# Kernel tuning notes

Measured on AMD Instinct MI355X. Metric: run time of the kernel, lower is better.

Reference implementation:

```python
import math
import jax
import jax.numpy as jnp
from jax import lax

D_MODEL = 1024
BATCH = 8
SEQ = 2048
DEPTH = 4

PLE_DIM = 256
MIX_WIDTH = 256
N_BRANCH = 4
S5_WIDTH = MIX_WIDTH
S5_GROUP = 16
S5_GROUPS = S5_WIDTH // S5_GROUP
S5_STATE = 64
MLA_HEADS = 4
MLA_NOPE = 64
MLA_ROPE = 32
MLA_V = 64
MLA_Q_LORA = 192
MLA_KV_LORA = 128
Q_BLOCK = 128
HG_HEADS = 4
HG_K = 64
HG_V = 64
HG_CHUNK = 16
RET_HEADS = 4
RET_K = 64
RET_V = 64
RET_CHUNK = 64
D_FF = 3584
N_EXPERTS = 8
TOP_K = 2
D_FF_EXPERT = 3584
MOE_BLOCK = 128
N_DENSE = (DEPTH + 1) // 2
N_MOE = DEPTH // 2
ROPE_BASE = 10000.0
EPS = 1e-5
NEG_INF = -1e30
ALPHA = (2 * DEPTH) ** 0.25
BETA = (8 * DEPTH) ** -0.25
IN_SPLITS = (S5_WIDTH, MLA_Q_LORA, MLA_KV_LORA, MLA_ROPE,
             HG_HEADS * HG_K, HG_HEADS * HG_K, HG_HEADS * HG_V, HG_HEADS * HG_V,
             RET_HEADS * RET_K, RET_HEADS * RET_K, RET_HEADS * RET_V, RET_HEADS * RET_V,
             N_BRANCH * D_MODEL)
D_IN = sum(IN_SPLITS)


def layer_norm(x, g, b):
    xf = x.astype(jnp.float32)
    mu = jnp.mean(xf, axis=-1, keepdims=True)
    var = jnp.mean(jnp.square(xf - mu), axis=-1, keepdims=True)
    return ((xf - mu) * lax.rsqrt(var + EPS) * g + b).astype(x.dtype)


def rms_norm(x, g):
    xf = x.astype(jnp.float32)
    return (xf * lax.rsqrt(jnp.mean(xf * xf, axis=-1, keepdims=True) + EPS) * g).astype(x.dtype)


def split_columns(h, sizes):
    out, start = [], 0
    for n in sizes:
        out.append(h[..., start:start + n])
        start += n
    return out


def rope_tables(positions, dim):
    half = dim // 2
    inv_freq = ROPE_BASE ** (-jnp.arange(half, dtype=jnp.float32) / half)
    ang = positions.astype(jnp.float32)[..., None] * inv_freq
    return jnp.cos(ang)[:, :, None, :], jnp.sin(ang)[:, :, None, :]


def apply_rope(x, cos, sin):
    half = x.shape[-1] // 2
    x1, x2 = x[..., :half], x[..., half:]
    return jnp.concatenate([x1 * cos - x2 * sin, x2 * cos + x1 * sin], axis=-1).astype(x.dtype)


def _complex_affine_combine(left, right):
    a1r, a1i, b1r, b1i = left
    a2r, a2i, b2r, b2i = right
    return (a2r * a1r - a2i * a1i, a2r * a1i + a2i * a1r,
            a2r * b1r - a2i * b1i + b2r, a2r * b1i + a2i * b1r + b2i)


def s5_mixer(u, a_re, a_im, log_dt, b_re, b_im, c_re, c_im, d_skip, w_glu):
    f32 = jnp.float32
    bsz, s, _ = u.shape
    uf = u.astype(f32)
    ug = uf.reshape(bsz, s, S5_GROUPS, S5_GROUP)
    dt = jnp.exp(log_dt.astype(f32))[:, None]
    lr, li = a_re.astype(f32), a_im.astype(f32)
    mag = jnp.exp(lr * dt)
    abar_re, abar_im = mag * jnp.cos(li * dt), mag * jnp.sin(li * dt)
    den = lr * lr + li * li
    num_re, num_im = abar_re - 1.0, abar_im
    coef_re = (num_re * lr + num_im * li) / den
    coef_im = (num_im * lr - num_re * li) / den
    br, bi = b_re.astype(f32), b_im.astype(f32)
    bbar_re = coef_re[..., None] * br - coef_im[..., None] * bi
    bbar_im = coef_re[..., None] * bi + coef_im[..., None] * br
    bu_re = jnp.einsum('bsgc,gpc->bsgp', ug, bbar_re)
    bu_im = jnp.einsum('bsgc,gpc->bsgp', ug, bbar_im)
    ar = jnp.broadcast_to(abar_re, bu_re.shape)
    ai = jnp.broadcast_to(abar_im, bu_re.shape)
    _, _, s_re, s_im = lax.associative_scan(_complex_affine_combine, (ar, ai, bu_re, bu_im), axis=1)
    y = (jnp.einsum('bsgp,gcp->bsgc', s_re, c_re.astype(f32))
         - jnp.einsum('bsgp,gcp->bsgc', s_im, c_im.astype(f32)))
    y = y.reshape(bsz, s, S5_WIDTH) + d_skip.astype(f32) * uf
    y = jax.nn.gelu(y)
    return (y * jax.nn.sigmoid(y @ w_glu.astype(f32))).astype(u.dtype)


def causal_mla_attention(q_nope, q_pe, k_nope, k_pe, v):
    bsz, s, h, _ = q_nope.shape
    nb = s // Q_BLOCK
    scale = (MLA_NOPE + MLA_ROPE) ** -0.5
    qn = q_nope.reshape(bsz, nb, Q_BLOCK, h, MLA_NOPE).swapaxes(0, 1)
    qp = q_pe.reshape(bsz, nb, Q_BLOCK, h, MLA_ROPE).swapaxes(0, 1)
    k_idx = jnp.arange(s)

    def one_block(args):
        blk, qn_b, qp_b = args
        sc = (jnp.einsum('bqhd,bkhd->bhqk', qn_b, k_nope)
              + jnp.einsum('bqhr,bkr->bhqk', qp_b, k_pe)).astype(jnp.float32) * scale
        q_idx = blk * Q_BLOCK + jnp.arange(Q_BLOCK)
        sc = jnp.where(k_idx[None, :] <= q_idx[:, None], sc, NEG_INF)
        w = jax.nn.softmax(sc, axis=-1).astype(v.dtype)
        return jnp.einsum('bhqk,bkhd->bqhd', w, v)

    out = lax.map(one_block, (jnp.arange(nb), qn, qp))
    return out.swapaxes(0, 1).reshape(bsz, s, h * MLA_V)


def mla_mixer(c_q, c_kv, k_rope, cos, sin, q_norm_g, kv_norm_g, w_uq, w_ukv):
    bsz, s, _ = c_q.shape
    q = (rms_norm(c_q, q_norm_g) @ w_uq).reshape(bsz, s, MLA_HEADS, MLA_NOPE + MLA_ROPE)
    q_nope, q_pe = q[..., :MLA_NOPE], apply_rope(q[..., MLA_NOPE:], cos, sin)
    kv = (rms_norm(c_kv, kv_norm_g) @ w_ukv).reshape(bsz, s, MLA_HEADS, MLA_NOPE + MLA_V)
    k_nope, v = kv[..., :MLA_NOPE], kv[..., MLA_NOPE:]
    k_pe = apply_rope(k_rope[:, :, None, :], cos, sin)[:, :, 0, :]
    return causal_mla_attention(q_nope, q_pe, k_nope, k_pe, v).astype(c_q.dtype)


def hgrn2_mixer(q, f, i_in, g, lb, norm_g):
    f32 = jnp.float32
    bsz, s, _ = q.shape
    n = s // HG_CHUNK
    lb = lb.astype(f32)
    ff = f.astype(f32)
    log_f = jnp.logaddexp(jnp.log(lb), jnp.log1p(-lb) + jax.nn.log_sigmoid(ff))
    k = (1.0 - lb) * jax.nn.sigmoid(-ff)
    qf = jax.nn.silu(q.astype(f32))

    def chunks(t, d):
        return t.reshape(bsz, n, HG_CHUNK, HG_HEADS, d).transpose(0, 3, 1, 2, 4)

    qc, kc, lfc = chunks(qf, HG_K), chunks(k, HG_K), chunks(log_f, HG_K)
    vc = chunks(i_in.astype(f32), HG_V)
    bcum = jnp.cumsum(lfc, axis=3)
    tri = jnp.tril(jnp.ones((HG_CHUNK, HG_CHUNK), dtype=bool))
    diff = bcum[..., :, None, :] - bcum[..., None, :, :]
    decay = jnp.exp(jnp.where(tri[:, :, None], diff, -jnp.inf))
    attn = jnp.einsum('bhntk,bhnsk,bhntsk->bhnts', qc, kc, decay)
    o_intra = jnp.einsum('bhnts,bhnsv->bhntv', attn, vc)
    b_last = bcum[..., -1:, :]
    kv_chunk = jnp.einsum('bhnck,bhncv->bhnkv', kc * jnp.exp(b_last - bcum), vc)
    chunk_decay = jnp.exp(b_last[..., 0, :])

    def step(state, inp):
        dec, kv = inp
        return dec[..., None] * state + kv, state

    init = jnp.zeros((bsz, HG_HEADS, HG_K, HG_V), f32)
    _, s_prev = lax.scan(step, init, (jnp.moveaxis(chunk_decay, 2, 0), jnp.moveaxis(kv_chunk, 2, 0)))
    s_prev = jnp.moveaxis(s_prev, 0, 2)
    o_inter = jnp.einsum('bhnck,bhnkv->bhncv', qc * jnp.exp(bcum), s_prev)
    o = (o_intra + o_inter).transpose(0, 2, 3, 1, 4).reshape(bsz, s, HG_HEADS, HG_V)
    o = rms_norm(o, norm_g.astype(f32).reshape(HG_HEADS, HG_V)).reshape(bsz, s, HG_HEADS * HG_V)
    return (o * jax.nn.silu(g.astype(f32))).astype(q.dtype)


def retention_mixer(q, k, v, g, cos, sin, gn_g, gn_b):
    f32 = jnp.float32
    bsz, s, _ = q.shape
    n = s // RET_CHUNK
    qh = apply_rope(q.astype(f32).reshape(bsz, s, RET_HEADS, RET_K), cos, sin) * RET_K ** -0.5
    kh = apply_rope(k.astype(f32).reshape(bsz, s, RET_HEADS, RET_K), cos, sin)
    vh = v.astype(f32).reshape(bsz, s, RET_HEADS, RET_V)

    def chunks(t):
        return t.reshape(bsz, n, RET_CHUNK, RET_HEADS, t.shape[-1]).transpose(0, 3, 1, 2, 4)

    qc, kc, vc = chunks(qh), chunks(kh), chunks(vh)
    log_gamma = jnp.log(1.0 - 2.0 ** (-5.0 - jnp.arange(RET_HEADS, dtype=f32)))
    t_idx = jnp.arange(RET_CHUNK, dtype=f32)
    rel = t_idx[:, None] - t_idx[None, :]
    dmat = jnp.where(rel >= 0, jnp.exp(jnp.maximum(rel, 0.0)[None] * log_gamma[:, None, None]), 0.0)
    scores = jnp.einsum('bhntd,bhnsd->bhnts', qc, kc) * dmat[None, :, None]
    o_intra = jnp.einsum('bhnts,bhnsv->bhntv', scores, vc)
    k_decay = jnp.exp((RET_CHUNK - 1 - t_idx)[None, :] * log_gamma[:, None])
    kv_chunk = jnp.einsum('bhnck,bhncv->bhnkv', kc * k_decay[None, :, None, :, None], vc)
    chunk_decay = jnp.exp(RET_CHUNK * log_gamma)[None, :, None, None]

    def step(state, kv):
        return chunk_decay * state + kv, state

    init = jnp.zeros((bsz, RET_HEADS, RET_K, RET_V), f32)
    _, s_prev = lax.scan(step, init, jnp.moveaxis(kv_chunk, 2, 0))
    s_prev = jnp.moveaxis(s_prev, 0, 2)
    q_decay = jnp.exp((t_idx + 1.0)[None, :] * log_gamma[:, None])
    o_inter = jnp.einsum('bhnck,bhnkv->bhncv', qc * q_decay[None, :, None, :, None], s_prev)
    o = (o_intra + o_inter).transpose(0, 2, 3, 1, 4).reshape(bsz, s, RET_HEADS, RET_V)
    o = layer_norm(o, gn_g.astype(f32).reshape(RET_HEADS, RET_V), gn_b.astype(f32).reshape(RET_HEADS, RET_V))
    return (jax.nn.silu(g.astype(f32)) * o.reshape(bsz, s, RET_HEADS * RET_V)).astype(q.dtype)


def swiglu(x, w_gate, w_up, w_down):
    return (jax.nn.silu(x @ w_gate) * (x @ w_up)) @ w_down


def moe_swiglu(x, w_router, w_gate, w_up, w_down):
    bsz, s, d = x.shape
    t = bsz * s
    xf = x.reshape(t, d)
# ... rest of the reference not shown
```

## Files before the change

kernel.hip:

```cpp
#include <hip/hip_runtime.h>
#include <cstdio>
#include <cstdint>

#ifndef MK_N_LAUNCHES
#define MK_N_LAUNCHES 1
#endif
#ifndef DUP_PHASE
#define DUP_PHASE -1
#endif
#define DUP_N 4
#ifndef DUP_VARIANT
#define DUP_VARIANT 0
#endif
#ifndef PHMASK
#define PHMASK 0xFFFF
#endif
#define PHON(k) (((PHMASK) >> (k)) & 1)
#ifndef ITMASK
#define ITMASK 15
#endif

#define LAS __attribute__((address_space(3)))
typedef unsigned short bf16_t;
typedef short bf16x8 __attribute__((ext_vector_type(8)));
typedef float f32x4 __attribute__((ext_vector_type(4)));
typedef float f32x2 __attribute__((ext_vector_type(2)));
typedef unsigned u32x4 __attribute__((ext_vector_type(4)));
typedef unsigned u32x2 __attribute__((ext_vector_type(2)));

constexpr int T = 16384, D = 1024, SEQ = 2048, NBATCH = 8, DEPTH = 4, DFF = 3584, NEXP = 8;
constexpr int HP = 6912;
constexpr int C_US5 = 0, C_CQ = 256, C_CKV = 512, C_KR = 640, C_HQ = 768, C_HF = 1024, C_HI = 1280, C_HG = 1536, C_RQ = 1792, C_RK = 2048, C_RV = 2304, C_RG = 2560, C_GATE = 2816;
constexpr float ALPHA = 1.6817928305074290f;
constexpr float EPS = 1e-5f;
constexpr float QSCALE = 0.10206207261596575f * 1.4426950408889634f;
constexpr int MOE_MAXT = 136;

constexpr size_t MiB = (size_t)1 << 20;
constexpr size_t WS_CTL = 0, CTL_BYTES = 1 * MiB;
constexpr size_t WS_WIN = 1 * MiB, WS_WB = 55 * MiB, WS_WO = 63 * MiB, WS_WPG = 71 * MiB, WS_WPP = 79 * MiB, WS_WFFU = 81 * MiB, WS_WFFD = 109 * MiB;
constexpr size_t WS_WMU = 123 * MiB, WS_WMD = 347 * MiB, WS_WUQ = 459 * MiB, WS_WUKV = 460 * MiB, WS_WGLU = 461 * MiB;
constexpr size_t WS_ROPEM = 462 * MiB, WS_ROPER = 464 * MiB, WS_S5P = 468 * MiB, WS_TOK = 469 * MiB;
constexpr size_t WS_XB = 470 * MiB, WS_PB = 502 * MiB, WS_PP = 534 * MiB, WS_PLE = 566 * MiB, WS_STAGE = 598 * MiB;
constexpr size_t WS_H = WS_STAGE, WS_Y = WS_STAGE + 216 * MiB, WS_S5PRE = WS_STAGE + 248 * MiB, WS_MIXB = WS_STAGE + 256 * MiB, WS_TMP = WS_STAGE + 288 * MiB;
constexpr size_t WS_Q = WS_STAGE + 288 * MiB, WS_K = WS_STAGE + 300 * MiB, WS_VT = WS_STAGE + 312 * MiB, WS_QR = WS_STAGE + 320 * MiB, WS_KR = WS_STAGE + 328 * MiB;
constexpr size_t WS_S5E = WS_STAGE + 336 * MiB, WS_S5C = WS_STAGE + 338 * MiB, WS_HGD = WS_STAGE + 340 * MiB, WS_HGE = WS_STAGE + 341 * MiB, WS_HGI = WS_STAGE + 357 * MiB;
constexpr size_t WS_RTE = WS_STAGE + 373 * MiB, WS_RTI = WS_STAGE + 389 * MiB;
constexpr size_t WS_HFF = WS_STAGE, WS_XG = WS_STAGE, WS_HM = WS_STAGE + 68 * MiB, WS_YM = WS_STAGE + 306 * MiB;
constexpr size_t WS_END = WS_STAGE + 405 * MiB;
constexpr size_t WS_X8 = 236 * MiB;
constexpr size_t S5P_ABAR = 0, S5P_BM = 64 * 1024, S5P_CM = 384 * 1024, S5P_LB = 704 * 1024;
constexpr size_t TOK_E = 0, TOK_POS = 128 * 1024, TOK_W = 256 * 1024, TOK_SLOT = 384 * 1024;
constexpr int CW_BAR = 4096, CW_MOE = 32768;

constexpr int LDS_BYTES = 160 * 1024;
constexpr int LDS_STAGE = 0;
constexpr int LDS_MISC = 128 * 1024;
constexpr int LDS_CTLW = 160 * 1024 - 64;

__device__ __forceinline__ float bf2f(bf16_t b) { return __uint_as_float(((unsigned)b) << 16); }
__device__ __forceinline__ unsigned cvt_pk_bf16(float lo, float hi) { unsigned r; asm volatile("v_cvt_pk_bf16_f32 %0, %1, %2" : "=v"(r) : "v"(lo), "v"(hi)); return r; }
__device__ __forceinline__ bf16_t f2bf(float f) { return (bf16_t)(cvt_pk_bf16(f, 0.f) & 0xffffu); }
__device__ __forceinline__ unsigned cvt4_fp8(float a, float b, float c, float d) { int w = 0; w = __builtin_amdgcn_cvt_pk_fp8_f32(a, b, w, false); w = __builtin_amdgcn_cvt_pk_fp8_f32(c, d, w, true); return (unsigned)w; }
__device__ __forceinline__ float sigmoidf_(float x) { return 1.0f / (1.0f + __expf(-x)); }
__device__ __forceinline__ float siluf_(float x) { return x / (1.0f + __expf(-x)); }
__device__ __forceinline__ float gelu_tanh(float v) { const float z = 0.7978845608028654f * (v + 0.044715f * v * v * v); const float th = 1.0f - 2.0f / (__expf(2.0f * z) + 1.0f); return 0.5f * v * (1.0f + th); }
__device__ __forceinline__ f32x4 mfma16(bf16x8 a, bf16x8 b, f32x4 c) { return __builtin_amdgcn_mfma_f32_16x16x32_bf16(a, b, c, 0, 0, 0); }
typedef int i32x8 __attribute__((ext_vector_type(8)));
typedef int i32x4 __attribute__((ext_vector_type(4)));
union Frag { bf16x8 v; unsigned u[4]; u32x2 d[2]; u32x4 q; unsigned short h[8]; };
#define WSYNC() asm volatile("s_waitcnt lgkmcnt(0)" ::: "memory")
#define VM_WAIT() asm volatile("s_waitcnt vmcnt(0)" ::: "memory")
__device__ __forceinline__ float wave_sum(float v) {
#pragma unroll
    for (int o = 1; o < 64; o <<= 1) v += __shfl_xor(v, o);
    return v;
}

namespace pg8 {
constexpr int BM = 256, BK = 64, HALF = 128, HTB = HALF * BK * 2, STAGE_BYTES = 8 * HTB, NXCD = 8, WGM = 8;
__host__ __device__ __forceinline__ int lds_byte(int r, int c) { const int st = (r >> 4) * 2 + (c >> 5), rr = r & 15, cc = c & 31, ob = rr * 64 + cc * 2; return st * 1024 + (ob ^ (((ob >> 9) & 1) << 5)); }
__host__ __device__ __forceinline__ void stage_rc(int b, int& R, int& C) { const int st = b / 1024, sb = b % 1024, swz = sb ^ (((sb >> 9) & 1) << 5); R = (st >> 1) * 16 + swz / 64; C = (st & 1) * 32 + (swz % 64) / 2; }
// ... 220 lines not shown
                        o[2 * j] = sigmoidf_(a) * plo; o[2 * j + 1] = sigmoidf_(b) * phi; }
                    u32x4 w; w.x = cvt_pk_bf16(o[0], o[1]); w.y = cvt_pk_bf16(o[2], o[3]); w.z = cvt_pk_bf16(o[4], o[5]); w.w = cvt_pk_bf16(o[6], o[7]);
                    *(u32x4*)(O + r * ldc + col0 + bj * HALF) = w; }
                if (m == 3) asm volatile("" ::: "memory"); }
    }
};
struct EpiBranch {
    static constexpr bool PERM = true, HALF_M = false, FP8 = false;
    const bf16_t* Hg; float* tmp; bf16_t* mixb;
    __device__ __forceinline__ void operator()(const Acc& acc, const Unit& u, int wr, int wc, int fr, int fq) const {
        const int n4 = u.pn >> 2, ct = u.pn & 3;
        const int row0 = u.pm * BM + wr * 64 + fr, col0 = ct * BM + wc * 32 + 8 * fq;
#pragma unroll
        for (int ai = 0; ai < 2; ++ai)
#pragma unroll
            for (int m = 0; m < 4; ++m) { const size_t r = (size_t)(row0 + ai * HALF + m * 16);
#pragma unroll
                for (int bj = 0; bj < 2; ++bj) { const int c = col0 + bj * HALF;
                    const u32x4 gv = *(const u32x4*)(Hg + r * HP + n4 * 1024 + c); const f32x4 v0 = acc[ai][bj][m][0], v1 = acc[ai][bj][m][1];
                    float o[8];
#pragma unroll
                    for (int j = 0; j < 4; ++j) { const unsigned gw = gv[j]; const float glo = __uint_as_float(gw << 16), ghi = __uint_as_float(gw & 0xffff0000u);
                        const float a = (j < 2) ? v0[2 * j] : v1[2 * j - 4], b = (j < 2) ? v0[2 * j + 1] : v1[2 * j - 3];
                        o[2 * j] = sigmoidf_(glo) * a; o[2 * j + 1] = sigmoidf_(ghi) * b; }
                    float* tp = tmp + r * 1024 + c;
                    if (n4 > 0) { const f32x4 p0 = *(const f32x4*)tp, p1 = *(const f32x4*)(tp + 4);
#pragma unroll
                        for (int j = 0; j < 4; ++j) { o[j] += p0[j]; o[4 + j] += p1[j]; } }
                    if (n4 < 3) { *(f32x4*)tp = (f32x4){o[0], o[1], o[2], o[3]}; *(f32x4*)(tp + 4) = (f32x4){o[4], o[5], o[6], o[7]}; }
                    else { u32x4 w; w.x = cvt_pk_bf16(o[0], o[1]); w.y = cvt_pk_bf16(o[2], o[3]); w.z = cvt_pk_bf16(o[4], o[5]); w.w = cvt_pk_bf16(o[6], o[7]); *(u32x4*)(mixb + r * 1024 + c) = w; } }
                if (m & 1) asm volatile("" ::: "memory"); }
    }
};
struct EpiBranchH {
    static constexpr bool PERM = true, HALF_M = true, FP8 = false;
    const bf16_t* Hg; bf16_t* mixb;
    __device__ __forceinline__ void operator()(Acc& acc, const Unit& u, int wr, int wc, int fr, int fq) const {
        const int n4 = u.pn >> 2, ct = u.pn & 3;
        const int row0 = u.pm * HALF + wr * 64 + fr, col0 = ct * BM + wc * 32 + 8 * fq;
#pragma unroll
        for (int m = 0; m < 4; ++m) { const size_t r = (size_t)(row0 + m * 16);
#pragma unroll
            for (int bj = 0; bj < 2; ++bj) { const int c = col0 + bj * HALF;
                const u32x4 gv = *(const u32x4*)(Hg + r * HP + n4 * 1024 + c);
                f32x4 g0, g1;
                g0[0] = sigmoidf_(__uint_as_float(gv.x << 16)); g0[1] = sigmoidf_(__uint_as_float(gv.x & 0xffff0000u)); g0[2] = sigmoidf_(__uint_as_float(gv.y << 16)); g0[3] = sigmoidf_(__uint_as_float(gv.y & 0xffff0000u));
                g1[0] = sigmoidf_(__uint_as_float(gv.z << 16)); g1[1] = sigmoidf_(__uint_as_float(gv.z & 0xffff0000u)); g1[2] = sigmoidf_(__uint_as_float(gv.w << 16)); g1[3] = sigmoidf_(__uint_as_float(gv.w & 0xffff0000u));
                const f32x4 p0 = g0 * acc[0][bj][m][0], p1 = g1 * acc[0][bj][m][1];
                if (n4 == 0) { acc[1][bj][m][0] = p0; acc[1][bj][m][1] = p1; } else { acc[1][bj][m][0] += p0; acc[1][bj][m][1] += p1; }
                if (n4 == 3) { const f32x4 o0 = acc[1][bj][m][0], o1 = acc[1][bj][m][1]; u32x4 w; w.x = cvt_pk_bf16(o0[0], o0[1]); w.y = cvt_pk_bf16(o0[2], o0[3]); w.z = cvt_pk_bf16(o1[0], o1[1]); w.w = cvt_pk_bf16(o1[2], o1[3]);
                    *(u32x4*)(mixb + r * 1024 + c) = w; } } }
    }
};
template <bool F8>
struct EpiResidT {
    static constexpr bool PERM = false, HALF_M = false, FP8 = F8;
    const float* base; float* out; const bf16_t* add; float sc;
    __device__ __forceinline__ void operator()(const Acc& acc, const Unit& u, int wr, int wc, int fr, int fq) const {
        const int row0 = u.pm * BM + wr * 64 + fr, col0 = u.pn * BM + wc * 32 + 4 * fq;
#pragma unroll
        for (int ai = 0; ai < 2; ++ai)
#pragma unroll
            for (int m = 0; m < 4; ++m) { const size_t off = (size_t)(row0 + ai * HALF + m * 16) * 1024 + col0;
#pragma unroll
                for (int bj = 0; bj < 2; ++bj)
#pragma unroll
                    for (int n = 0; n < 2; ++n) { const size_t o = off + bj * HALF + n * 16; const f32x4 bs = *(const f32x4*)(base + o); f32x4 v = bs * ALPHA + acc[ai][bj][m][n] * sc;
                        if (add) { const u32x2 av = *(const u32x2*)(add + o); v[0] += __uint_as_float(av.x << 16); v[1] += __uint_as_float(av.x & 0xffff0000u); v[2] += __uint_as_float(av.y << 16); v[3] += __uint_as_float(av.y & 0xffff0000u); }
                        *(f32x4*)(out + o) = v; }
                if (m & 1) asm volatile("" ::: "memory"); }
    }
};
typedef EpiResidT<false> EpiResid;
struct EpiQ {
    static constexpr bool PERM = false, HALF_M = false, FP8 = false;
    bf16_t* Qb; const float* ropeM; const LAS float* rs;
    __device__ __forceinline__ void operator()(const Acc& acc, const Unit& u, int wr, int wc, int fr, int fq) const {
#pragma unroll
        for (int bj = 0; bj < 2; ++bj) { const int gb = u.pn * BM + bj * HALF + wc * 32; if (gb >= 384) continue;
            const int hd = gb / 96, part = (gb % 96) / 32;
// ... 108 lines not shown
    return P;
}
#define IN_F(k) ((const float*)F.in[k])
#define WSP(T_, off) ((T_*)(F.ws + (off)))

__device__ __forceinline__ void tr_item(const float* W, int N, bf16_t* WT, int ldd, int drow0, int k0, int n0, const float* kscale, LAS float* scr, int lane) {
#pragma unroll 8
    for (int i = 0; i < 32; ++i) { const int kk = 2 * i + (lane >> 5); scr[kk * 33 + (lane & 31)] = W[(size_t)(k0 + kk) * N + n0 + (lane & 31)]; }
    WSYNC();
    const int c = lane & 7;
    float ks[8];
#pragma unroll
    for (int q = 0; q < 8; ++q) ks[q] = kscale ? kscale[k0 + 8 * c + q] : 1.0f;
#pragma unroll
    for (int j = 0; j < 4; ++j) { const int n = (lane >> 3) + 8 * j; const LAS float* s = scr + (8 * c) * 33 + n;
        u32x4 o; o.x = cvt_pk_bf16(s[0 * 33] * ks[0], s[1 * 33] * ks[1]); o.y = cvt_pk_bf16(s[2 * 33] * ks[2], s[3 * 33] * ks[3]); o.z = cvt_pk_bf16(s[4 * 33] * ks[4], s[5 * 33] * ks[5]); o.w = cvt_pk_bf16(s[6 * 33] * ks[6], s[7 * 33] * ks[7]);
        *(u32x4*)(WT + (size_t)(drow0 + n) * ldd + k0 + 8 * c) = o; }
    WSYNC();
}
__device__ __forceinline__ void tr_item8(const float* W, int N, unsigned char* WT, int ldd, int drow0, int k0, int n0, float scale, LAS float* scr, int lane) {
#pragma unroll 8
    for (int i = 0; i < 32; ++i) { const int kk = 2 * i + (lane >> 5); scr[kk * 33 + (lane & 31)] = W[(size_t)(k0 + kk) * N + n0 + (lane & 31)]; }
    WSYNC();
    const int c = lane & 3;
#pragma unroll
    for (int j = 0; j < 2; ++j) { const int n = (lane >> 2) + 16 * j; const LAS float* s = scr + (16 * c) * 33 + n;
        u32x4 o;
        o.x = cvt4_fp8(s[0 * 33] * scale, s[1 * 33] * scale, s[2 * 33] * scale, s[3 * 33] * scale); o.y = cvt4_fp8(s[4 * 33] * scale, s[5 * 33] * scale, s[6 * 33] * scale, s[7 * 33] * scale);
        o.z = cvt4_fp8(s[8 * 33] * scale, s[9 * 33] * scale, s[10 * 33] * scale, s[11 * 33] * scale); o.w = cvt4_fp8(s[12 * 33] * scale, s[13 * 33] * scale, s[14 * 33] * scale, s[15 * 33] * scale);
        *(u32x4*)(WT + (size_t)(drow0 + n) * ldd + k0 + 16 * c) = o; }
    WSYNC();
}
template <int MAP>
__device__ __forceinline__ bool tr_job8(int& r, const float* W, int batch, int K, int N, unsigned char* dst, size_t dstride, int ldd, float scale, LAS float* scr, int lane) {
    const int nkb = K / 64, nnb = N / 32, per = nkb * nnb, total = per * batch;
    if (r >= total) { r -= total; return false; }
    const int bi = r / per, q = r % per, kb = q / nnb, nb = q % nnb, n0 = nb * 32;
    int drow0;
    if (MAP == 0) drow0 = n0; else drow0 = (n0 >> 7) * 256 + (n0 & 127) + (MAP == 3 ? 128 : 0);
    tr_item8(W + (size_t)bi * K * N, N, dst + (size_t)bi * dstride, ldd, drow0, kb * 64, n0, scale, scr, lane);
    return true;
}
__device__ __forceinline__ int win_map(int n) {
    if (n < 448) return n;
    if (n < 576) return C_CKV + (n - 448);
    if (n < 608) return C_KR + (n - 576);
    return C_HQ + (n - 608);
}
template <int MAP>
__device__ __forceinline__ bool tr_job(int& r, const float* W, int batch, int K, int N, bf16_t* dst, size_t dstride, int ldd, const float* kscale, int ksstride, LAS float* scr, int lane) {
    const int nkb = K / 64, nnb = N / 32, per = nkb * nnb, total = per * batch;
    if (r >= total) { r -= total; return false; }
    const int bi = r / per, q = r % per, kb = q / nnb, nb = q % nnb, n0 = nb * 32;
    int drow0;
    if (MAP == 0) drow0 = n0; else if (MAP == 1) drow0 = win_map(n0); else drow0 = (n0 >> 7) * 256 + (n0 & 127) + (MAP == 3 ? 128 : 0);
    tr_item(W + (size_t)bi * K * N, N, dst + (size_t)bi * dstride, ldd, drow0, kb * 64, n0, kscale ? kscale + bi * ksstride : nullptr, scr, lane);
    return true;
}
__device__ __forceinline__ void p0_prologue(const Frame& F) {
    LAS float* scr = (LAS float*)(F.lds + LDS_STAGE + F.wave * 16384);
    const int lane = F.lane;
    constexpr int NITEMS = 4 * 16 * 211 + 4 * 4 * 8 + 4 * 3 * 12 + 4 * 2 * 16 + 16 * 4 * 32 + 4 * 16 * 32 + 2 * 2 * 16 * 112 + 2 * 56 * 32 + 2 * 16 * 16 * 112 + 16 * 56 * 32 + 4 * 16 * 32 + 4 * 4 * 32;
    for (int it = F.gw; it < NITEMS; it += F.NGW) {
        int r = it;
        if (tr_job8<2>(r, IN_F(29), 16, 1024, DFF, WSP(unsigned char, WS_WMU), (size_t)7168 * 1024, 1024, 64.0f, scr, lane)) continue;
        if (tr_job8<3>(r, IN_F(30), 16, 1024, DFF, WSP(unsigned char, WS_WMU), (size_t)7168 * 1024, 1024, 64.0f, scr, lane)) continue;
        if (tr_job8<0>(r, IN_F(31), 16, DFF, 1024, WSP(unsigned char, WS_WMD), (size_t)1024 * DFF, DFF, 128.0f, scr, lane)) continue;
        if (tr_job<1>(r, IN_F(3), 4, 1024, 6752, WSP(bf16_t, WS_WIN), (size_t)HP * 1024, 1024, nullptr, 0, scr, lane)) continue;
        if (tr_job8<2>(r, IN_F(25), 2, 1024, DFF, WSP(unsigned char, WS_WFFU), (size_t)7168 * 1024, 1024, 64.0f, scr, lane)) continue;
        if (tr_job8<3>(r, IN_F(26), 2, 1024, DFF, WSP(unsigned char, WS_WFFU), (size_t)7168 * 1024, 1024, 64.0f, scr, lane)) continue;
        if (tr_job8<0>(r, IN_F(27), 2, DFF, 1024, WSP(unsigned char, WS_WFFD), (size_t)1024 * DFF, DFF, 128.0f, scr, lane)) continue;
        if (tr_job<0>(r, IN_F(21), 16, 256, 1024, WSP(bf16_t, WS_WB), (size_t)1024 * 256, 256, nullptr, 0, scr, lane)) continue;
        if (tr_job<0>(r, IN_F(22), 4, 1024, 1024, WSP(bf16_t, WS_WO), (size_t)1024 * 1024, 1024, nullptr, 0, scr, lane)) continue;
        if (tr_job<0>(r, IN_F(32), 4, 1024, 1024, WSP(bf16_t, WS_WPG), (size_t)1024 * 1024, 1024, nullptr, 0, scr, lane)) continue;
        if (tr_job<0>(r, IN_F(33), 4, 256, 1024, WSP(bf16_t, WS_WPP), (size_t)1024 * 256, 256, nullptr, 0, scr, lane)) continue;
        if (tr_job<0>(r, IN_F(12), 4, 256, 256, WSP(bf16_t, WS_WGLU), (size_t)256 * 256, 256, nullptr, 0, scr, lane)) continue;
        if (tr_job<0>(r, IN_F(15), 4, 192, 384, WSP(bf16_t, WS_WUQ), (size_t)512 * 256, 256, IN_F(13), 192, scr, lane)) continue;
        tr_job<0>(r, IN_F(16), 4, 128, 512, WSP(bf16_t, WS_WUKV), (size_t)512 * 256, 256, IN_F(14), 128, scr, lane);
    }
    const int gt = F.bid * 512 + F.tid, NT_ = F.G * 512;
    { bf16_t* uq = WSP(bf16_t, WS_WUQ); bf16_t* ukv = WSP(bf16_t, WS_WUKV);
      for (int i = gt; i < 4 * 512 * 256; i += NT_) { const int n = (i >> 8) & 511, k = i & 255; if (n >= 384 || k >= 192) uq[i] = 0; if (k >= 128) ukv[i] = 0; }
      bf16_t* win = WSP(bf16_t, WS_WIN);
      for (int i = gt; i < 4 * 160 * 1024; i += NT_) { const int l = i / (160 * 1024), q = i % (160 * 1024), rr = q >> 10, k = q & 1023; const int row = rr < 64 ? 448 + rr : 672 + (rr - 64); win[((size_t)l * HP + row) * 1024 + k] = 0; } }
    { const f32x4* x4 = (const f32x4*)IN_F(0); u32x2* xb = WSP(u32x2, WS_XB);
      for (int i = gt; i < T * D / 4; i += NT_) { const f32x4 v = x4[i]; u32x2 w; w.x = cvt_pk_bf16(v[0], v[1]); w.y = cvt_pk_bf16(v[2], v[3]); xb[i] = w; }
      const f32x4* p4 = (const f32x4*)IN_F(1); u32x2* pb = WSP(u32x2, WS_PB);
      for (int i = gt; i < DEPTH * T * 256 / 4; i += NT_) { const f32x4 v = p4[i]; u32x2 w; w.x = cvt_pk_bf16(v[0], v[1]); w.y = cvt_pk_bf16(v[2], v[3]); pb[i] = w; } }
    { const int* pos = (const int*)F.in[2]; float* rm = WSP(float, WS_ROPEM); float* rr = WSP(float, WS_ROPER);
      for (int i = gt; i < T * 48; i += NT_) { const int t = i / 48, j = i % 48; const bool isM = j < 16; const int jj = isM ? j : j - 16; const float half = isM ? 16.f : 32.f;
          const float inv = exp2f(-(float)jj / half * 13.287712379549449f);
          const float ang = (float)pos[t] * inv;
          const double ad = (double)ang, k2 = __builtin_rint(ad * 0.15915494309189535); const float red = (float)(ad - k2 * 6.283185307179586);
          const float c = __cosf(red), s = __sinf(red);
          if (isM) { rm[t * 32 + jj] = c; rm[t * 32 + 16 + jj] = s; } else { rr[t * 64 + jj] = c; rr[t * 64 + 32 + jj] = s; } } }
    { float* abar = (float*)(F.ws + WS_S5P + S5P_ABAR); bf16_t* Bm = (bf16_t*)(F.ws + WS_S5P + S5P_BM); bf16_t* Cm = (bf16_t*)(F.ws + WS_S5P + S5P_CM);
      for (int i = gt; i < DEPTH * 16 * 64; i += NT_) { const int lg = i >> 6, p = i & 63;
          const float dt = __expf(IN_F(6)[lg]), lr = IN_F(4)[i], li = IN_F(5)[i];
          const float mag = __expf(lr * dt); const double ad = (double)(li * dt), k2 = __builtin_rint(ad * 0.15915494309189535); const float red = (float)(ad - k2 * 6.283185307179586);
          const float are = mag * __cosf(red), aim = mag * __sinf(red);
          abar[i * 2] = are; abar[i * 2 + 1] = aim;
          const float den = lr * lr + li * li, nre = are - 1.0f, nim = aim;
          const float cre = (nre * lr + nim * li) / den, cim = (nim * lr - nre * li) / den;
          const float* br = IN_F(7) + (size_t)i * 16; const float* bi = IN_F(8) + (size_t)i * 16;
#pragma unroll
          for (int c = 0; c < 16; ++c) { Bm[((size_t)lg * 128 + p) * 16 + c] = f2bf(cre * br[c] - cim * bi[c]); Bm[((size_t)lg * 128 + 64 + p) * 16 + c] = f2bf(cre * bi[c] + cim * br[c]); }
#pragma unroll
          for (int c = 0; c < 16; ++c) { Cm[((size_t)lg * 16 + c) * 128 + p] = f2bf(IN_F(9)[((size_t)lg * 16 + c) * 64 + p]); Cm[((size_t)lg * 16 + c) * 128 + 64 + p] = f2bf(-IN_F(10)[((size_t)lg * 16 + c) * 64 + p]); } }
      float* lb = (float*)(F.ws + WS_S5P + S5P_LB);
      for (int i = gt; i < 256; i += NT_) { float r0 = IN_F(17)[i], r1 = IN_F(17)[256 + i], r2 = IN_F(17)[512 + i], r3 = IN_F(17)[768 + i]; const float mx = fmaxf(fmaxf(r0, r1), fmaxf(r2, r3));
          const float e0 = __expf(r0 - mx), e1 = __expf(r1 - mx), e2 = __expf(r2 - mx), e3 = __expf(r3 - mx), s = e0 + e1 + e2 + e3;
          lb[i] = 0.f; lb[256 + i] = e1 / s; lb[512 + i] = (e1 + e2) / s; lb[768 + i] = (e1 + e2 + e3) / s; } }
}

template <bool OUT>
__device__ __forceinline__ void s5_item(const Frame& F, int layer, int idx, LAS unsigned char* scr) {
    const int lane = F.lane + vzero(), r16 = lane & 15, g4 = lane >> 4;
    const int bg = idx >> 5, n = idx & 31, b = bg >> 4, g = bg & 15;
    LAS float* bu = (LAS float*)scr;
// ... 470 lines not shown
        for (int q = 0; q < 4; ++q) { const int slot = moe_ts(o, ee[q]) * 256 + pp[q]; ((u32x4*)(XG + (size_t)slot * 1024))[lane] = a[q]; if (lane == 0) tsl[i0 + q] = slot; }
    }
    int npad_pre = 0;
#pragma unroll
    for (int e = 0; e < 8; ++e) { const int start = moe_ts(o, e) * 256 + cnt[e], end = (e == 7 ? o.ts8 : moe_ts(o, e + 1)) * 256, np = end - start;
        for (int i = F.gw; i < np; i += F.NGW) ((u32x4*)(XG + (size_t)(start + i) * 1024))[lane] = (u32x4){0u, 0u, 0u, 0u};
        npad_pre += np; }
    (void)npad_pre;
}
template <bool MOE>
__device__ __forceinline__ void ln2_phase(const Frame& F, int layer) {
    const int lane = F.lane; bf16_t* XB = WSP(bf16_t, WS_XB);
    const bf16_t* YM = WSP(const bf16_t, WS_YM); const bf16_t* PLE = WSP(const bf16_t, WS_PLE);
    const int* tsl = (const int*)(F.ws + WS_TOK + TOK_SLOT); const float* tw = (const float*)(F.ws + WS_TOK + TOK_W);
    f32x4 nx[4]; u32x2 na[4], nc[4], np_[4]; float nw0 = 0.f, nw1 = 0.f;
#define LN2_LOAD(t_) do { const int tt_ = (t_); const float* xr_ = F.out + (size_t)tt_ * 1024; \
        _Pragma("unroll") for (int j = 0; j < 4; ++j) nx[j] = *(const f32x4*)(xr_ + 4 * lane + 256 * j); \
        if (MOE) { const int s0_ = tsl[tt_ * 2], s1_ = tsl[tt_ * 2 + 1]; nw0 = tw[tt_ * 2]; nw1 = tw[tt_ * 2 + 1]; \
            _Pragma("unroll") for (int j = 0; j < 4; ++j) { na[j] = *(const u32x2*)(YM + (size_t)s0_ * 1024 + 4 * lane + 256 * j); nc[j] = *(const u32x2*)(YM + (size_t)s1_ * 1024 + 4 * lane + 256 * j); np_[j] = *(const u32x2*)(PLE + (size_t)tt_ * 1024 + 4 * lane + 256 * j); } } } while (0)
    if (F.gw < T) LN2_LOAD(F.gw);
    for (int t = F.gw; t < T; t += F.NGW) { float* xr = F.out + (size_t)t * 1024; f32x4 v[4];
#pragma unroll
        for (int j = 0; j < 4; ++j) v[j] = nx[j];
        if (MOE) { const float w0 = nw0, w1 = nw1;
#pragma unroll
            for (int j = 0; j < 4; ++j) { const u32x2 a = na[j], c = nc[j], p = np_[j];
                f32x4 f;
                f[0] = w0 * __uint_as_float(a.x << 16) + w1 * __uint_as_float(c.x << 16) + __uint_as_float(p.x << 16);
                f[1] = w0 * __uint_as_float(a.x & 0xffff0000u) + w1 * __uint_as_float(c.x & 0xffff0000u) + __uint_as_float(p.x & 0xffff0000u);
                f[2] = w0 * __uint_as_float(a.y << 16) + w1 * __uint_as_float(c.y << 16) + __uint_as_float(p.y << 16);
                f[3] = w0 * __uint_as_float(a.y & 0xffff0000u) + w1 * __uint_as_float(c.y & 0xffff0000u) + __uint_as_float(p.y & 0xffff0000u);
                v[j] = v[j] * ALPHA + f; } }
        if (t + F.NGW < T) LN2_LOAD(t + F.NGW);
        ln_row_write(v, IN_F(34) + layer * 1024, IN_F(35) + layer * 1024, xr, XB + (size_t)t * 1024, lane);
    }
#undef LN2_LOAD
}

constexpr int PH_PER_LAYER = 12, N_PHASES = 1 + DEPTH * PH_PER_LAYER;
__global__ void __launch_bounds__(512, 2) hybrid_fwd(Args args) {
    extern __shared__ __attribute__((aligned(16))) unsigned char lds_raw[];
    Frame F0;
    F0.lds = (LAS unsigned char*)lds_raw; F0.ws = args.ws; F0.in = args.in; F0.out = args.out;
    F0.tid = threadIdx.x; F0.lane = F0.tid & 63; F0.wave = __builtin_amdgcn_readfirstlane(F0.tid >> 6); F0.G = gridDim.x; F0.bid = blockIdx.x; F0.gw = F0.bid * 8 + F0.wave; F0.NGW = F0.G * 8;
    volatile LAS unsigned* ctlw = (volatile LAS unsigned*)(F0.lds + LDS_CTLW);
    if (F0.tid < 16) ctlw[F0.tid] = 0u;
    __syncthreads();
    const int lo = args.ph_lo, hi = args.ph_hi; const int VAR = args.variant;
    XcdBarrier bar; bar.bar = (unsigned*)(F0.ws + WS_CTL) + CW_BAR + args.bar_region * XCD_BAR_WORDS; bar.x = 0; bar.st = ctlw;
    if (hi - lo > 1) bar = xcd_barrier_post((unsigned*)(F0.ws + WS_CTL) + CW_BAR + args.bar_region * XCD_BAR_WORDS, ctlw);
#define IN_PH(k) (lo <= (k) && (k) < hi)
#define SEAM(k) do { if ((k) + 1 < hi) { XcdBarrier bb_ = bar; bb_.bar = bar.bar + opaque0(); xcd_barrier(bb_); } } while (0)

    if (PHON(12) && IN_PH(0)) { const Frame F = reframe(F0); p0_prologue(F); SEAM(0); }

    for (int layer = 0; layer < DEPTH; ++layer) {
        const int pb = 1 + layer * PH_PER_LAYER;
        const bool moe = (layer & 1) != 0;
        if (PHON(0) && IN_PH(pb + 0)) { const Frame F = reframe(F0); const int L = layer + opaque0(); LAS unsigned char* stage = F.lds + LDS_STAGE; LAS unsigned char* wscr = F.lds + LDS_STAGE + F.wave * 16384; (void)wscr; (void)stage;
            { pg8::Gemm g{WSP(const bf16_t, WS_XB), WSP(const bf16_t, WS_WIN) + (size_t)L * HP * 1024, 1024, 1024, 1024, VAR};
              pg8::OrderStd S; S.init(T / 256, HP / 256, F.G, F.bid); pg8::EpiBf16 E{WSP(bf16_t, WS_H), HP, HP / 256, 1.0f};
              pg8::gemm_phase(stage, g, S, E); }
            { const int L2 = L + opaque0(); pg8::Gemm g{WSP(const bf16_t, WS_PB) + (size_t)L2 * T * 256, WSP(const bf16_t, WS_WPP) + (size_t)L2 * 1024 * 256, 256, 256, 256, VAR};
              const int nshort = F.G - (1728 % F.G); pg8::OrderLin S{(F.G == 256) ? F.bid - 192 : F.bid, (F.G == 256) ? 64 : F.G, 256, 4}; (void)nshort;
              pg8::EpiBf16 E{WSP(bf16_t, WS_PP), 1024, 4, 1.0f};
              pg8::gemm_phase(stage, g, S, E); }
            SEAM(pb + 0);
        }
        if (PHON(1) && IN_PH(pb + 1)) { const Frame F = reframe(F0); const int L = layer + opaque0(); LAS unsigned char* stage = F.lds + LDS_STAGE; LAS unsigned char* wscr = F.lds + LDS_STAGE + F.wave * 16384; (void)wscr; (void)stage;
            const bf16_t* H = WSP(const bf16_t, WS_H);
            LAS float* rs = (LAS float*)(F.lds + LDS_MISC);
            if (!(VAR & 16)) { const int vb = F.bid;
                const int pm = vb >> 2, kind = (vb >> 1) & 1, pn = vb & 1;
                __syncthreads();
                { const int lr = F.tid >> 1, hf = F.tid & 1; const int nper = kind ? 64 : 96;
                  const u32x4* src = (const u32x4*)(H + (size_t)(pm * 256 + lr) * HP + (kind ? C_CKV : C_CQ) + hf * nper);
                  u32x4 v[12];
#pragma unroll
                  for (int q = 0; q < 12; ++q) v[q] = (q < 8 || kind == 0) ? src[q] : (u32x4){0u, 0u, 0u, 0u};
                  float ss = 0.f;
#pragma unroll
                  for (int q = 0; q < 12; ++q)
#pragma unroll
                      for (int j = 0; j < 4; ++j) { const float lo = __uint_as_float(v[q][j] << 16), hi = __uint_as_float(v[q][j] & 0xffff0000u); ss += lo * lo + hi * hi; }
                  ss += __shfl_xor(ss, 1);
                  if (hf == 0) rs[lr] = rsqrtf(ss / (kind ? 128.0f : 192.0f) + EPS); }
                __syncthreads();
                if (kind == 0) { pg8::Gemm g{H + C_CQ, WSP(const bf16_t, WS_WUQ) + (size_t)L * 512 * 256, HP, 256, 256, VAR}; pg8::OrderOne S{pm, pn, true};
                    pg8::EpiQ E{WSP(bf16_t, WS_Q), WSP(const float, WS_ROPEM), rs}; pg8::gemm_phase(stage, g, S, E); }
                else { pg8::Gemm g{H + C_CKV, WSP(const bf16_t, WS_WUKV) + (size_t)L * 512 * 256, HP, 256, 256, VAR}; pg8::OrderOne S{pm, pn, true};
                    pg8::EpiKV E{WSP(bf16_t, WS_K), WSP(bf16_t, WS_VT), rs}; pg8::gemm_phase(stage, g, S, E);
                    if (pn == 0) { const float* rope = WSP(const float, WS_ROPEM); bf16_t* Kb = WSP(bf16_t, WS_K);
#pragma unroll
                        for (int i8 = 0; i8 < 8; ++i8) { const int i = F.tid + i8 * 512; const int lr = i >> 4, j = i & 15, t = pm * 256 + lr, b = t >> 11, s = t & 2047;
                            const float x1 = bf2f(H[(size_t)t * HP + C_KR + j]), x2 = bf2f(H[(size_t)t * HP + C_KR + 16 + j]), c = rope[t * 32 + j], sn = rope[t * 32 + 16 + j];
                            const bf16_t o1 = f2bf(x1 * c - x2 * sn), o2 = f2bf(x2 * c + x1 * sn);
#pragma unroll
                            for (int hd = 0; hd < 4; ++hd) { bf16_t* kp = Kb + ((size_t)((b * 4 + hd) * SEQ + s)) * 96; kp[64 + j] = o1; kp[80 + j] = o2; } } } }
            }
            __syncthreads();
            for (int it = F.gw; it < 1024 + 1024 + 4096; it += F.NGW) {
                if (it < 1024) { if (!(VAR & 2)) hg_item<false>(F, L, it, wscr); }
                else if (it < 2048) { if (!(VAR & 4)) ret_item1(F, it - 1024, wscr); }
                else { if (!(VAR & 8)) s5_item<false>(F, L, it - 2048, wscr); }
            }
            SEAM(pb + 1);
        }
        if (PHON(2) && IN_PH(pb + 2)) { const Frame F = reframe(F0); const int L = layer + opaque0(); LAS unsigned char* stage = F.lds + LDS_STAGE; LAS unsigned char* wscr = F.lds + LDS_STAGE + F.wave * 16384; (void)wscr; (void)stage; s5_carry(F, L); hg_carry(F); ret_carry(F); SEAM(pb + 2); }
        if (PHON(3) && IN_PH(pb + 3)) { const Frame F = reframe(F0); const int L = layer + opaque0(); LAS unsigned char* stage = F.lds + LDS_STAGE; LAS unsigned char* wscr = F.lds + LDS_STAGE + F.wave * 16384; (void)wscr; (void)stage;
            if (!(VAR & 16)) { const int vb = F.bid; const int bh = vb >> 3, j = vb & 7; attn_unit(F, bh, 15 - j); attn_unit(F, bh, j); }
            __syncthreads();
            for (int it = F.gw; it < 1024 + 1024 + 4096; it += F.NGW) {
                if (it < 1024) { if (!(VAR & 2)) hg_item<true>(F, L, it, wscr); }
                else if (it < 2048) { if (!(VAR & 4)) ret_item3(F, L, it - 1024, wscr); }
                else { if (!(VAR & 8)) s5_item<true>(F, L, it - 2048, wscr); }
            }
            SEAM(pb + 3);
        }
        if (PHON(4) && IN_PH(pb + 4)) { const Frame F = reframe(F0); const int L = layer + opaque0(); LAS unsigned char* stage = F.lds + LDS_STAGE; LAS unsigned char* wscr = F.lds + LDS_STAGE + F.wave * 16384; (void)wscr; (void)stage;
            pg8::Gemm g{WSP(const bf16_t, WS_S5PRE), WSP(const bf16_t, WS_WGLU) + (size_t)L * 256 * 256, 256, 256, 256, VAR};
            pg8::OrderLin S{F.bid, F.G, 64, 1}; pg8::EpiSigMul E{WSP(bf16_t, WS_Y), 1024, WSP(const bf16_t, WS_S5PRE), 256};
            pg8::gemm_phase(stage, g, S, E);
            SEAM(pb + 4);
        }
        if (PHON(5) && IN_PH(pb + 5)) { const Frame F = reframe(F0); const int L = layer + opaque0(); LAS unsigned char* stage = F.lds + LDS_STAGE; LAS unsigned char* wscr = F.lds + LDS_STAGE + F.wave * 16384; (void)wscr; (void)stage;
            pg8::Gemm g{WSP(const bf16_t, WS_Y), WSP(const bf16_t, WS_WB) + (size_t)L * 4 * 1024 * 256, 1024, 256, 256, VAR};
            pg8::OrderBranch S{F.bid, F.G}; pg8::EpiBranchH E{WSP(const bf16_t, WS_H) + C_GATE, WSP(bf16_t, WS_MIXB)};
            pg8::gemm_phase(stage, g, S, E);
            SEAM(pb + 5);
        }
        if (PHON(6) && IN_PH(pb + 6)) { const Frame F = reframe(F0); const int L = layer + opaque0(); LAS unsigned char* stage = F.lds + LDS_STAGE; LAS unsigned char* wscr = F.lds + LDS_STAGE + F.wave * 16384; (void)wscr; (void)stage;
            pg8::Gemm g{WSP(const bf16_t, WS_MIXB), WSP(const bf16_t, WS_WO) + (size_t)L * 1024 * 1024, 1024, 1024, 1024, VAR};
            pg8::OrderStd S; S.init(T / 256, 4, F.G, F.bid); pg8::EpiResid E{L == 0 ? IN_F(0) : (const float*)F.out, F.out, nullptr, 1.0f};
            pg8::gemm_phase(stage, g, S, E);
            SEAM(pb + 6);
        }
        if (PHON(7) && IN_PH(pb + 7)) { const Frame F = reframe(F0); const int L = layer + opaque0(); LAS unsigned char* stage = F.lds + LDS_STAGE; LAS unsigned char* wscr = F.lds + LDS_STAGE + F.wave * 16384; (void)wscr; (void)stage; if (moe) ln1_phase<true>(F, L); else ln1_phase<false>(F, L); SEAM(pb + 7); }
        if (!moe) {
            if (PHON(8) && IN_PH(pb + 8)) { const Frame F = reframe(F0); const int L = layer + opaque0(); LAS unsigned char* stage = F.lds + LDS_STAGE; LAS unsigned char* wscr = F.lds + LDS_STAGE + F.wave * 16384; (void)wscr; (void)stage;
                { pg8::Gemm g{WSP(const unsigned char, WS_X8), WSP(const unsigned char, WS_WFFU) + (size_t)(L >> 1) * 7168 * 1024, 1024, 1024, 1024, VAR};
                  pg8::OrderStd S; S.init(T / 256, 28, F.G, F.bid); pg8::EpiSwiglu8 E{WSP(unsigned char, WS_HFF), DFF, 28};
                  pg8::gemm_phase(stage, g, S, E); }
                { const int L2 = L + opaque0(); pg8::Gemm g{WSP(const bf16_t, WS_XB), WSP(const bf16_t, WS_WPG) + (size_t)L2 * 1024 * 1024, 1024, 1024, 1024, VAR};
                  pg8::OrderStd S; S.init(T / 256, 4, F.G, F.bid); pg8::EpiSigMul E{WSP(bf16_t, WS_PLE), 1024, WSP(const bf16_t, WS_PP), 1024};
                  pg8::gemm_phase(stage, g, S, E); }
                SEAM(pb + 8);
            }
            if (PHON(9) && IN_PH(pb + 9)) { const Frame F = reframe(F0); const int L = layer + opaque0(); LAS unsigned char* stage = F.lds + LDS_STAGE; LAS unsigned char* wscr = F.lds + LDS_STAGE + F.wave * 16384; (void)wscr; (void)stage;
                pg8::Gemm g{WSP(const unsigned char, WS_HFF), WSP(const unsigned char, WS_WFFD) + (size_t)(L >> 1) * 1024 * DFF, DFF, DFF, DFF, VAR};
                pg8::OrderStd S; S.init(T / 256, 4, F.G, F.bid); pg8::EpiResidT<true> E{(const float*)F.out, F.out, WSP(const bf16_t, WS_PLE), 0.00048828125f};
                pg8::gemm_phase(stage, g, S, E);
                SEAM(pb + 9);
            }
            if (PHON(10) && IN_PH(pb + 10)) { const Frame F = reframe(F0); const int L = layer + opaque0(); LAS unsigned char* stage = F.lds + LDS_STAGE; LAS unsigned char* wscr = F.lds + LDS_STAGE + F.wave * 16384; (void)wscr; (void)stage; ln2_phase<false>(F, L); if (hi > pb + 12) { XcdBarrier bb_ = bar; bb_.bar = bar.bar + opaque0(); xcd_barrier(bb_); } }
        } else {
            if (PHON(8) && IN_PH(pb + 8)) { const Frame F = reframe(F0); const int L = layer + opaque0(); LAS unsigned char* stage = F.lds + LDS_STAGE; LAS unsigned char* wscr = F.lds + LDS_STAGE + F.wave * 16384; (void)wscr; (void)stage;
                moe_gather(F, L);
                { const int L2 = L + opaque0(); pg8::Gemm g{WSP(const bf16_t, WS_XB), WSP(const bf16_t, WS_WPG) + (size_t)L2 * 1024 * 1024, 1024, 1024, 1024, VAR};
                  pg8::OrderStd S; S.init(T / 256, 4, F.G, F.bid); pg8::EpiSigMul E{WSP(bf16_t, WS_PLE), 1024, WSP(const bf16_t, WS_PP), 1024};
                  pg8::gemm_phase(stage, g, S, E); }
// ... 55 lines not shown
```

Before: 4.952 ms.

## Compute branch gate logits in FP8 GEMM and store quantized sigmoid gates

Splits the input projection so the 4096 gate-logit columns come from a separate FP8 GEMM (on an FP8 copy of x written during layer norm), while the remaining 2816 columns stay bf16. The gate GEMM epilogue applies sigmoid and stores the gates as 8-bit unsigned values. The branch epilogue then reads 1 byte per gate instead of 2 and drops its sigmoid work. This cuts GEMM cost and gate traffic, but the gate logits lose precision through FP8 inputs and 8-bit gate quantization.

```diff
diff --git a/kernel.hip b/kernel.hip
--- a/kernel.hip
+++ b/kernel.hip
@@ -29,7 +29,7 @@
 typedef unsigned u32x2 __attribute__((ext_vector_type(2)));
 
 constexpr int T = 16384, D = 1024, SEQ = 2048, NBATCH = 8, DEPTH = 4, DFF = 3584, NEXP = 8;
-constexpr int HP = 6912;
+constexpr int HP = 2816;
 constexpr int C_US5 = 0, C_CQ = 256, C_CKV = 512, C_KR = 640, C_HQ = 768, C_HF = 1024, C_HI = 1280, C_HG = 1536, C_RQ = 1792, C_RK = 2048, C_RV = 2304, C_RG = 2560, C_GATE = 2816;
 constexpr float ALPHA = 1.6817928305074290f;
 constexpr float EPS = 1e-5f;
@@ -48,6 +48,8 @@
 constexpr size_t WS_RTE = WS_STAGE + 373 * MiB, WS_RTI = WS_STAGE + 389 * MiB;
 constexpr size_t WS_HFF = WS_STAGE, WS_XG = WS_STAGE, WS_HM = WS_STAGE + 68 * MiB, WS_YM = WS_STAGE + 306 * MiB;
 constexpr size_t WS_END = WS_STAGE + 405 * MiB;
+constexpr size_t WS_WIN8 = 252 * MiB;
+constexpr size_t WS_G8 = WS_STAGE + 96 * MiB;
 constexpr size_t WS_X8 = 236 * MiB;
 constexpr size_t S5P_ABAR = 0, S5P_BM = 64 * 1024, S5P_CM = 384 * 1024, S5P_LB = 704 * 1024;
 constexpr size_t TOK_E = 0, TOK_POS = 128 * 1024, TOK_W = 256 * 1024, TOK_SLOT = 384 * 1024;
@@ -334,9 +336,28 @@
                 if (m & 1) asm volatile("" ::: "memory"); }
     }
 };
+struct EpiGate8 {
+    static constexpr bool PERM = true, HALF_M = false, FP8 = true;
+    unsigned char* O;
+    __device__ __forceinline__ void operator()(const Acc& acc, const Unit& u, int wr, int wc, int fr, int fq) const {
+        const int row0 = u.pm * BM + wr * 64 + fr, col0 = u.pn * BM + wc * 32 + 8 * fq;
+#pragma unroll
+        for (int ai = 0; ai < 2; ++ai)
+#pragma unroll
+            for (int m = 0; m < 4; ++m) { unsigned char* rowp = O + (size_t)(row0 + ai * HALF + m * 16) * 4096 + col0;
+#pragma unroll
+                for (int bj = 0; bj < 2; ++bj) { unsigned w[2];
+#pragma unroll
+                    for (int n = 0; n < 2; ++n) { const f32x4 v = acc[ai][bj][m][n]; unsigned q = 0;
+#pragma unroll
+                        for (int j = 0; j < 4; ++j) q |= (unsigned)(255.0f * sigmoidf_(v[j] * 0.03125f) + 0.5f) << (8 * j);
+                        w[n] = q; }
+                    *(u32x2*)(rowp + bj * HALF) = (u32x2){w[0], w[1]}; } }
+    }
+};
 struct EpiBranchH {
     static constexpr bool PERM = true, HALF_M = true, FP8 = false;
-    const bf16_t* Hg; bf16_t* mixb;
+    const unsigned char* G8; bf16_t* mixb;
     __device__ __forceinline__ void operator()(Acc& acc, const Unit& u, int wr, int wc, int fr, int fq) const {
         const int n4 = u.pn >> 2, ct = u.pn & 3;
         const int row0 = u.pm * HALF + wr * 64 + fr, col0 = ct * BM + wc * 32 + 8 * fq;
@@ -344,10 +365,10 @@
         for (int m = 0; m < 4; ++m) { const size_t r = (size_t)(row0 + m * 16);
 #pragma unroll
             for (int bj = 0; bj < 2; ++bj) { const int c = col0 + bj * HALF;
-                const u32x4 gv = *(const u32x4*)(Hg + r * HP + n4 * 1024 + c);
-                f32x4 g0, g1;
-                g0[0] = sigmoidf_(__uint_as_float(gv.x << 16)); g0[1] = sigmoidf_(__uint_as_float(gv.x & 0xffff0000u)); g0[2] = sigmoidf_(__uint_as_float(gv.y << 16)); g0[3] = sigmoidf_(__uint_as_float(gv.y & 0xffff0000u));
-                g1[0] = sigmoidf_(__uint_as_float(gv.z << 16)); g1[1] = sigmoidf_(__uint_as_float(gv.z & 0xffff0000u)); g1[2] = sigmoidf_(__uint_as_float(gv.w << 16)); g1[3] = sigmoidf_(__uint_as_float(gv.w & 0xffff0000u));
+                const u32x2 gv = *(const u32x2*)(G8 + r * 4096 + n4 * 1024 + c);
+                f32x4 g0, g1; const float k255 = 1.0f / 255.0f;
+                g0[0] = (float)(gv.x & 0xffu) * k255; g0[1] = (float)((gv.x >> 8) & 0xffu) * k255; g0[2] = (float)((gv.x >> 16) & 0xffu) * k255; g0[3] = (float)(gv.x >> 24) * k255;
+                g1[0] = (float)(gv.y & 0xffu) * k255; g1[1] = (float)((gv.y >> 8) & 0xffu) * k255; g1[2] = (float)((gv.y >> 16) & 0xffu) * k255; g1[3] = (float)(gv.y >> 24) * k255;
                 const f32x4 p0 = g0 * acc[0][bj][m][0], p1 = g1 * acc[0][bj][m][1];
                 if (n4 == 0) { acc[1][bj][m][0] = p0; acc[1][bj][m][1] = p1; } else { acc[1][bj][m][0] += p0; acc[1][bj][m][1] += p1; }
                 if (n4 == 3) { const f32x4 o0 = acc[1][bj][m][0], o1 = acc[1][bj][m][1]; u32x4 w; w.x = cvt_pk_bf16(o0[0], o0[1]); w.y = cvt_pk_bf16(o0[2], o0[3]); w.z = cvt_pk_bf16(o1[0], o1[1]); w.w = cvt_pk_bf16(o1[2], o1[3]);
@@ -522,8 +543,8 @@
     WSYNC();
 }
 template <int MAP>
-__device__ __forceinline__ bool tr_job8(int& r, const float* W, int batch, int K, int N, unsigned char* dst, size_t dstride, int ldd, float scale, LAS float* scr, int lane) {
-    const int nkb = K / 64, nnb = N / 32, per = nkb * nnb, total = per * batch;
+__device__ __forceinline__ bool tr_job8(int& r, const float* W, int batch, int K, int N, unsigned char* dst, size_t dstride, int ldd, float scale, LAS float* scr, int lane, int ncols = 0) {
+    const int nkb = K / 64, nnb = (ncols ? ncols : N) / 32, per = nkb * nnb, total = per * batch;
     if (r >= total) { r -= total; return false; }
     const int bi = r / per, q = r % per, kb = q / nnb, nb = q % nnb, n0 = nb * 32;
     int drow0;
@@ -538,8 +559,8 @@
     return C_HQ + (n - 608);
 }
 template <int MAP>
-__device__ __forceinline__ bool tr_job(int& r, const float* W, int batch, int K, int N, bf16_t* dst, size_t dstride, int ldd, const float* kscale, int ksstride, LAS float* scr, int lane) {
-    const int nkb = K / 64, nnb = N / 32, per = nkb * nnb, total = per * batch;
+__device__ __forceinline__ bool tr_job(int& r, const float* W, int batch, int K, int N, bf16_t* dst, size_t dstride, int ldd, const float* kscale, int ksstride, LAS float* scr, int lane, int ncols = 0) {
+    const int nkb = K / 64, nnb = (ncols ? ncols : N) / 32, per = nkb * nnb, total = per * batch;
     if (r >= total) { r -= total; return false; }
     const int bi = r / per, q = r % per, kb = q / nnb, nb = q % nnb, n0 = nb * 32;
     int drow0;
@@ -556,7 +577,8 @@
         if (tr_job8<2>(r, IN_F(29), 16, 1024, DFF, WSP(unsigned char, WS_WMU), (size_t)7168 * 1024, 1024, 64.0f, scr, lane)) continue;
         if (tr_job8<3>(r, IN_F(30), 16, 1024, DFF, WSP(unsigned char, WS_WMU), (size_t)7168 * 1024, 1024, 64.0f, scr, lane)) continue;
         if (tr_job8<0>(r, IN_F(31), 16, DFF, 1024, WSP(unsigned char, WS_WMD), (size_t)1024 * DFF, DFF, 128.0f, scr, lane)) continue;
-        if (tr_job<1>(r, IN_F(3), 4, 1024, 6752, WSP(bf16_t, WS_WIN), (size_t)HP * 1024, 1024, nullptr, 0, scr, lane)) continue;
+        if (tr_job<1>(r, IN_F(3), 4, 1024, 6752, WSP(bf16_t, WS_WIN), (size_t)HP * 1024, 1024, nullptr, 0, scr, lane, 2656)) continue;
+        if (tr_job8<0>(r, IN_F(3) + 2656, 4, 1024, 6752, WSP(unsigned char, WS_WIN8), (size_t)4096 * 1024, 1024, 32.0f, scr, lane, 4096)) continue;
         if (tr_job8<2>(r, IN_F(25), 2, 1024, DFF, WSP(unsigned char, WS_WFFU), (size_t)7168 * 1024, 1024, 64.0f, scr, lane)) continue;
         if (tr_job8<3>(r, IN_F(26), 2, 1024, DFF, WSP(unsigned char, WS_WFFU), (size_t)7168 * 1024, 1024, 64.0f, scr, lane)) continue;
         if (tr_job8<0>(r, IN_F(27), 2, DFF, 1024, WSP(unsigned char, WS_WFFD), (size_t)1024 * DFF, DFF, 128.0f, scr, lane)) continue;
@@ -574,7 +596,8 @@
       bf16_t* win = WSP(bf16_t, WS_WIN);
       for (int i = gt; i < 4 * 160 * 1024; i += NT_) { const int l = i / (160 * 1024), q = i % (160 * 1024), rr = q >> 10, k = q & 1023; const int row = rr < 64 ? 448 + rr : 672 + (rr - 64); win[((size_t)l * HP + row) * 1024 + k] = 0; } }
     { const f32x4* x4 = (const f32x4*)IN_F(0); u32x2* xb = WSP(u32x2, WS_XB);
-      for (int i = gt; i < T * D / 4; i += NT_) { const f32x4 v = x4[i]; u32x2 w; w.x = cvt_pk_bf16(v[0], v[1]); w.y = cvt_pk_bf16(v[2], v[3]); xb[i] = w; }
+      unsigned* x8 = WSP(unsigned, WS_X8);
+      for (int i = gt; i < T * D / 4; i += NT_) { const f32x4 v = x4[i]; u32x2 w; w.x = cvt_pk_bf16(v[0], v[1]); w.y = cvt_pk_bf16(v[2], v[3]); xb[i] = w; x8[i] = cvt4_fp8(v[0], v[1], v[2], v[3]); }
       const f32x4* p4 = (const f32x4*)IN_F(1); u32x2* pb = WSP(u32x2, WS_PB);
       for (int i = gt; i < DEPTH * T * 256 / 4; i += NT_) { const f32x4 v = p4[i]; u32x2 w; w.x = cvt_pk_bf16(v[0], v[1]); w.y = cvt_pk_bf16(v[2], v[3]); pb[i] = w; } }
     { const int* pos = (const int*)F.in[2]; float* rm = WSP(float, WS_ROPEM); float* rr = WSP(float, WS_ROPER);
@@ -1111,7 +1134,7 @@
                 f[3] = w0 * __uint_as_float(a.y & 0xffff0000u) + w1 * __uint_as_float(c.y & 0xffff0000u) + __uint_as_float(p.y & 0xffff0000u);
                 v[j] = v[j] * ALPHA + f; } }
         if (t + F.NGW < T) LN2_LOAD(t + F.NGW);
-        ln_row_write(v, IN_F(34) + layer * 1024, IN_F(35) + layer * 1024, xr, XB + (size_t)t * 1024, lane);
+        ln_row_write(v, IN_F(34) + layer * 1024, IN_F(35) + layer * 1024, xr, XB + (size_t)t * 1024, lane, WSP(unsigned char, WS_X8) + (size_t)t * 1024);
     }
 #undef LN2_LOAD
 }
@@ -1139,6 +1162,9 @@
         if (PHON(0) && IN_PH(pb + 0)) { const Frame F = reframe(F0); const int L = layer + opaque0(); LAS unsigned char* stage = F.lds + LDS_STAGE; LAS unsigned char* wscr = F.lds + LDS_STAGE + F.wave * 16384; (void)wscr; (void)stage;
             { pg8::Gemm g{WSP(const bf16_t, WS_XB), WSP(const bf16_t, WS_WIN) + (size_t)L * HP * 1024, 1024, 1024, 1024, VAR};
               pg8::OrderStd S; S.init(T / 256, HP / 256, F.G, F.bid); pg8::EpiBf16 E{WSP(bf16_t, WS_H), HP, HP / 256, 1.0f};
+              pg8::gemm_phase(stage, g, S, E); }
+            { const int L3 = L + opaque0(); pg8::Gemm g{WSP(const unsigned char, WS_X8), WSP(const unsigned char, WS_WIN8) + (size_t)L3 * 4096 * 1024, 1024, 1024, 1024, VAR};
+              pg8::OrderStd S; S.init(T / 256, 16, F.G, F.bid); pg8::EpiGate8 E{WSP(unsigned char, WS_G8)};
               pg8::gemm_phase(stage, g, S, E); }
             { const int L2 = L + opaque0(); pg8::Gemm g{WSP(const bf16_t, WS_PB) + (size_t)L2 * T * 256, WSP(const bf16_t, WS_WPP) + (size_t)L2 * 1024 * 256, 256, 256, 256, VAR};
               const int nshort = F.G - (1728 % F.G); pg8::OrderLin S{(F.G == 256) ? F.bid - 192 : F.bid, (F.G == 256) ? 64 : F.G, 256, 4}; (void)nshort;
@@ -1204,7 +1230,7 @@
         }
         if (PHON(5) && IN_PH(pb + 5)) { const Frame F = reframe(F0); const int L = layer + opaque0(); LAS unsigned char* stage = F.lds + LDS_STAGE; LAS unsigned char* wscr = F.lds + LDS_STAGE + F.wave * 16384; (void)wscr; (void)stage;
             pg8::Gemm g{WSP(const bf16_t, WS_Y), WSP(const bf16_t, WS_WB) + (size_t)L * 4 * 1024 * 256, 1024, 256, 256, VAR};
-            pg8::OrderBranch S{F.bid, F.G}; pg8::EpiBranchH E{WSP(const bf16_t, WS_H) + C_GATE, WSP(bf16_t, WS_MIXB)};
+            pg8::OrderBranch S{F.bid, F.G}; pg8::EpiBranchH E{WSP(const unsigned char, WS_G8), WSP(bf16_t, WS_MIXB)};
             pg8::gemm_phase(stage, g, S, E);
             SEAM(pb + 5);
         }
```

After: 4.763 ms. 1.04x faster.
